# Performance work log

Hardware: AMD Instinct MI355X
Metric: run time of the kernel (lower is better)

Reference implementation:

```python
"""Hybrid chunk-causal streaming-encoder layer (Hymba-style parallel head groups).

Per layer (macaron):
  x = x + 1/2 * SwiGLU_1(RMSNorm(x))
  h = RMSNorm(x); one combined input projection -> [q | k | v | rnn_x | rnn_gate]
      group A: differential attention (4 heads, two softmax maps per head, QK-norm,
               partial rotary on first quarter of each 64-d map head, block-causal chunk mask)
      group B: Griffin recurrent branch (causal depthwise conv width 4 -> RG-LRU, gelu gate)
  x = x + W_out [A_out | B_out]
  x = x + 1/2 * SwiGLU_2(RMSNorm(x))

Inputs:  x (BATCH, SEQ, D_MODEL) float32, positions (BATCH, SEQ) int32, per-layer params
         stacked with a leading DEPTH axis.
Output:  (BATCH, SEQ, D_MODEL).
"""
import math
import jax, jax.numpy as jnp
from jax import lax

D_MODEL = 1024
BATCH = 16
SEQ = 2048
DEPTH = 1

CHUNK = 64
Q_BLOCK = 128
D_MIX = D_MODEL
N_DIFF_HEADS = 4
DIFF_HEAD_DIM = 64
DIFF_V_DIM = 2 * DIFF_HEAD_DIM
D_ATTN = N_DIFF_HEADS * DIFF_V_DIM
D_RNN = D_MIX - D_ATTN
N_RNN_BLOCKS = 8
RNN_BLOCK = D_RNN // N_RNN_BLOCKS
CONV_WIDTH = 4
RG_C = 8.0
ROPE_THETA = 500000.0
ROPE_DIM = DIFF_HEAD_DIM // 4
D_FF = 2816
D_IN_PROJ = 3 * D_ATTN + 2 * D_RNN
EPS = 1e-6
NEG_INF = -1e30


def rms_norm(x, g):
    xf = x.astype(jnp.float32)
    y = xf * lax.rsqrt(jnp.mean(xf * xf, axis=-1, keepdims=True) + EPS)
    return (y * g.astype(jnp.float32)).astype(x.dtype)


def swiglu_ffn(h, w_in, w_out):
    gu = h @ w_in
    g, u = jnp.split(gu, 2, axis=-1)
    return (jax.nn.silu(g) * u) @ w_out


def rope_tables(positions):
    inv_freq = ROPE_THETA ** (-jnp.arange(0, ROPE_DIM, 2, dtype=jnp.float32) / ROPE_DIM)
    ang = positions.astype(jnp.float32)[..., None] * inv_freq
    return jnp.cos(ang)[:, :, None, None, :], jnp.sin(ang)[:, :, None, None, :]


def apply_partial_rope(x, cos, sin):
    xf = x.astype(jnp.float32)
    half = ROPE_DIM // 2
    x1, x2, rest = xf[..., :half], xf[..., half:ROPE_DIM], xf[..., ROPE_DIM:]
    out = jnp.concatenate([x1 * cos - x2 * sin, x2 * cos + x1 * sin, rest], axis=-1)
    return out.astype(x.dtype)


def diff_attention(q, k, v, cos, sin, q_norm, k_norm, lam, subln_norm, lambda_init):
    B, S, _ = q.shape
    q = q.reshape(B, S, N_DIFF_HEADS, 2, DIFF_HEAD_DIM)
    k = k.reshape(B, S, N_DIFF_HEADS, 2, DIFF_HEAD_DIM)
    v = v.reshape(B, S, N_DIFF_HEADS, DIFF_V_DIM)
    q = apply_partial_rope(rms_norm(q, q_norm), cos, sin)
    k = apply_partial_rope(rms_norm(k, k_norm), cos, sin)
    scale = DIFF_HEAD_DIM ** -0.5
    q = q.transpose(0, 2, 3, 1, 4) * scale
    k = k.transpose(0, 2, 3, 1, 4)
    v = v.transpose(0, 2, 1, 3)
    outs = []
    for blk in range(S // Q_BLOCK):
        q0 = blk * Q_BLOCK
        q1 = q0 + Q_BLOCK
        s = jnp.einsum('bhmqd,bhmkd->bhmqk', q[:, :, :, q0:q1], k[:, :, :, :q1]).astype(jnp.float32)
        q_chunk = (q0 + jnp.arange(Q_BLOCK)) // CHUNK
        k_chunk = jnp.arange(q1) // CHUNK
        mask = k_chunk[None, :] <= q_chunk[:, None]
        s = jnp.where(mask, s, NEG_INF)
        p = jax.nn.softmax(s, axis=-1)
        a = p[:, :, 0] - lam * p[:, :, 1]
        outs.append(jnp.einsum('bhqk,bhkd->bhqd', a.astype(v.dtype), v[:, :, :q1]))
    o = jnp.concatenate(outs, axis=2)
    o = rms_norm(o, subln_norm) * (1.0 - lambda_init)
    return o.transpose(0, 2, 1, 3).reshape(B, S, D_ATTN)


def _linear_combine(e1, e2):
    a1, b1 = e1
    a2, b2 = e2
    return a1 * a2, a2 * b1 + b2


def rg_lru_branch(xr, gate, conv_w, conv_b, w_a, b_a, w_x, b_x, a_param):
    B, S, _ = xr.shape
    xc = lax.conv_general_dilated(
        xr, conv_w[:, None, :], window_strides=(1,), padding=[(CONV_WIDTH - 1, 0)],
        dimension_numbers=('NWC', 'WIO', 'NWC'), feature_group_count=D_RNN) + conv_b
    xb = xc.reshape(B, S, N_RNN_BLOCKS, RNN_BLOCK)
    r = jax.nn.sigmoid((jnp.einsum('bsnc,ncd->bsnd', xb, w_a).reshape(B, S, D_RNN) + b_a).astype(jnp.float32))
    i = jax.nn.sigmoid((jnp.einsum('bsnc,ncd->bsnd', xb, w_x).reshape(B, S, D_RNN) + b_x).astype(jnp.float32))
    log_a = -RG_C * r * jax.nn.softplus(-a_param.astype(jnp.float32))
    a = jnp.exp(log_a)
    mult = jnp.sqrt(-jnp.expm1(2.0 * log_a))
    b = mult * i * xc.astype(jnp.float32)
    _, h = lax.associative_scan(_linear_combine, (a, b), axis=1)
    y = h * jax.nn.gelu(gate.astype(jnp.float32), approximate=True)
    return y.astype(xr.dtype)


def setup_inputs(seed: int = 0) -> dict:
    key = jax.random.key(seed)
    ks = jax.random.split(key, 26)
    f32 = jnp.float32

    def nrm(k, shape, scale):
        return jax.random.normal(k, shape, f32) * scale

    def gain(k, shape):
        return 1.0 + 0.05 * jax.random.normal(k, shape, f32)

    x = jax.random.normal(ks[0], (BATCH, SEQ, D_MODEL), f32)
    start = jax.random.randint(ks[1], (BATCH, 1), 0, 8 * SEQ, dtype=jnp.int32)
    positions = start + jnp.arange(SEQ, dtype=jnp.int32)[None, :]
    a_init = jax.random.uniform(ks[21], (DEPTH, D_RNN), f32, 0.9, 0.999)
    return {
        "x": x,
        "positions": positions,
        "ffn1_norm": gain(ks[2], (DEPTH, D_MODEL)),
        "ffn1_w_in": nrm(ks[3], (DEPTH, D_MODEL, 2 * D_FF), D_MODEL ** -0.5),
        "ffn1_w_out": nrm(ks[4], (DEPTH, D_FF, D_MODEL), D_FF ** -0.5),
        "mix_norm": gain(ks[5], (DEPTH, D_MODEL)),
        "w_in_proj": nrm(ks[6], (DEPTH, D_MODEL, D_IN_PROJ), D_MODEL ** -0.5),
        "q_norm": gain(ks[7], (DEPTH, DIFF_HEAD_DIM)),
        "k_norm": gain(ks[8], (DEPTH, DIFF_HEAD_DIM)),
        "lambda_q1": nrm(ks[9], (DEPTH, DIFF_HEAD_DIM), 0.1),
        "lambda_k1": nrm(ks[10], (DEPTH, DIFF_HEAD_DIM), 0.1),
        "lambda_q2": nrm(ks[11], (DEPTH, DIFF_HEAD_DIM), 0.1),
        "lambda_k2": nrm(ks[12], (DEPTH, DIFF_HEAD_DIM), 0.1),
        "subln_norm": gain(ks[13], (DEPTH, DIFF_V_DIM)),
        "conv_w": nrm(ks[14], (DEPTH, CONV_WIDTH, D_RNN), CONV_WIDTH ** -0.5),
        "conv_b": nrm(ks[15], (DEPTH, D_RNN), 0.01),
        "rg_w_a": nrm(ks[16], (DEPTH, N_RNN_BLOCKS, RNN_BLOCK, RNN_BLOCK), RNN_BLOCK ** -0.5),
        "rg_b_a": nrm(ks[17], (DEPTH, D_RNN), 0.01),
        "rg_w_x": nrm(ks[18], (DEPTH, N_RNN_BLOCKS, RNN_BLOCK, RNN_BLOCK), RNN_BLOCK ** -0.5),
        "rg_b_x": nrm(ks[19], (DEPTH, D_RNN), 0.01),
        "rg_a_param": jnp.log(a_init) - jnp.log1p(-a_init),
        "w_out_proj": nrm(ks[20], (DEPTH, D_MIX, D_MODEL), D_MIX ** -0.5),
        "ffn2_norm": gain(ks[22], (DEPTH, D_MODEL)),
        "ffn2_w_in": nrm(ks[23], (DEPTH, D_MODEL, 2 * D_FF), D_MODEL ** -0.5),
        "ffn2_w_out": nrm(ks[24], (DEPTH, D_FF, D_MODEL), D_FF ** -0.5),
    }


def reference(x, positions, ffn1_norm, ffn1_w_in, ffn1_w_out, mix_norm, w_in_proj,
              q_norm, k_norm, lambda_q1, lambda_k1, lambda_q2, lambda_k2, subln_norm,
              conv_w, conv_b, rg_w_a, rg_b_a, rg_w_x, rg_b_x, rg_a_param, w_out_proj,
              ffn2_norm, ffn2_w_in, ffn2_w_out):
    cos, sin = rope_tables(positions)
    for l in range(DEPTH):
        lambda_init = 0.8 - 0.6 * math.exp(-0.3 * l)
        x = x + 0.5 * swiglu_ffn(rms_norm(x, ffn1_norm[l]), ffn1_w_in[l], ffn1_w_out[l])
        h = rms_norm(x, mix_norm[l])
        proj = h @ w_in_proj[l]
        q, k, v, xr, gate = jnp.split(
            proj, [D_ATTN, 2 * D_ATTN, 3 * D_ATTN, 3 * D_ATTN + D_RNN], axis=-1)
        lam = (jnp.exp(jnp.sum(lambda_q1[l].astype(jnp.float32) * lambda_k1[l].astype(jnp.float32)))
               - jnp.exp(jnp.sum(lambda_q2[l].astype(jnp.float32) * lambda_k2[l].astype(jnp.float32)))
               + lambda_init)
        y_attn = diff_attention(q, k, v, cos, sin, q_norm[l], k_norm[l], lam,
                                subln_norm[l], lambda_init)
        y_rnn = rg_lru_branch(xr, gate, conv_w[l], conv_b[l], rg_w_a[l], rg_b_a[l],
                              rg_w_x[l], rg_b_x[l], rg_a_param[l])
        x = x + jnp.concatenate([y_attn, y_rnn], axis=-1) @ w_out_proj[l]
        x = x + 0.5 * swiglu_ffn(rms_norm(x, ffn2_norm[l]), ffn2_w_in[l], ffn2_w_out[l])
    return x
```

## Files before the change

kernel.hip:

```cpp
#include <hip/hip_runtime.h>
#include <hip/hip_cooperative_groups.h>
#include <cstdio>
#include <cstdint>
#include <cmath>
namespace cg = cooperative_groups;

constexpr int DM = 1024, BATCH = 16, SEQ = 2048, MTOK = BATCH * SEQ;
constexpr int DFF = 2816, NFF = 2 * DFF, DATTN = 512, DRNN = 512, NPROJ = 2560;
constexpr int PQ = DFF;
constexpr float EPS = 1e-6f;
constexpr float LAMBDA_INIT = 0.2f;

typedef unsigned short bf16;
#define LAS __attribute__((address_space(3)))
typedef unsigned v4u __attribute__((ext_vector_type(4)));
typedef float v4f __attribute__((ext_vector_type(4)));

__device__ __forceinline__ unsigned f2bf(float f) { unsigned u = __builtin_bit_cast(unsigned, f); return (u + 0x7fffu + ((u >> 16) & 1u)) >> 16; }
typedef float f32x2_h __attribute__((ext_vector_type(2))); typedef __bf16 bf16x2_h __attribute__((ext_vector_type(2)));
__device__ __forceinline__ unsigned pk2(float lo, float hi) { const f32x2_h v = {lo, hi}; return __builtin_bit_cast(unsigned, __builtin_convertvector(v, bf16x2_h)); }
__device__ __forceinline__ float bf2f(bf16 h) { return __builtin_bit_cast(float, (unsigned)h << 16); }
__device__ __forceinline__ float wave_sum(float v) {
#pragma unroll
    for (int o = 1; o < 64; o <<= 1) v += __shfl_xor(v, o);
// ... 236 lines not shown
            PG8_STAGE(PG8_SB(0, 1), b2 + hstep, voffB);
            PG8_WAIT_V(6); PG8_BAR; PG8_MMA(1, 1, At, B1); PG8_BAR;
            PG8_LDB(B0, 1, 0); PG8_SCHED; PG8_LDA(At, 1, 0); PG8_STAGE(PG8_SA(0, 1), a2 + hstep, voffA);
            PG8_WAIT_L(8); PG8_BAR; PG8_WAIT_L(0); PG8_MMA(0, 0, At, B0); PG8_BAR; PG8_SCHED;
            PG8_LDB(B1, 1, 1); PG8_STAGE(PG8_SB(1, 0), b3, voffB);
            PG8_BAR; PG8_WAIT_L(0); PG8_MMA(0, 1, At, B1); PG8_BAR;
            PG8_LDA(At, 1, 1); PG8_STAGE(PG8_SA(1, 0), a3, voffA);
            PG8_BAR; PG8_WAIT_L(0); PG8_MMA(1, 0, At, B0); PG8_BAR; PG8_SCHED;
            PG8_STAGE(PG8_SB(1, 1), b3 + hstep, voffB);
            PG8_WAIT_V(6); PG8_BAR; PG8_MMA(1, 1, At, B1); PG8_BAR;
            }
        }
        if constexpr (ALIGN_EPI) { if (wr == 0) PG8_BAR; }
        if constexpr (!Epi::AFTER_DRAIN) { E(acc, cur, wr, wc, fr, fq); S.done(cur); }
        if (!has_next) break;
#pragma unroll
        for (int a = 0; a < 2; ++a)
#pragma unroll
            for (int b = 0; b < 2; ++b)
#pragma unroll
                for (int m = 0; m < 4; ++m)
#pragma unroll
                    for (int n = 0; n < 2; ++n) acc[a][b][m][n] = (f32x4){0.f, 0.f, 0.f, 0.f};
        cur = nxt; cA = nA; cB = nB; ++ui;
        if constexpr (ALIGN_EPI) { if (wr == 1) PG8_BAR; }
    }
    PG8_WAIT_V(0);
    if constexpr (!ALIGN_EPI) { if (wr == 0) PG8_BAR; }
    PG8_BAR;
    if constexpr (Epi::AFTER_DRAIN) { E.fused(acc, cur, wr, wc, fr, fq, lds, wid, lane); S.done(cur); }
#undef PG8_SA
#undef PG8_SB
#undef PG8_STAGE
#undef PG8_LDA
#undef PG8_LDB
#undef PG8_MMA
#undef PG8_WAIT_V
#undef PG8_WAIT_L
#undef PG8_BAR
#undef PG8_SCHED
}
}

#ifndef ATT_PROBE
#define ATT_PROBE 0
#endif
namespace attn {
using bf16x8 = __attribute__((ext_vector_type(8))) short;
using s16x4 = __attribute__((ext_vector_type(4))) short;
using f32x16 = __attribute__((ext_vector_type(16))) float;
using u32x4 = __attribute__((ext_vector_type(4))) unsigned;
typedef short v4i16_t __attribute__((ext_vector_type(4)));
typedef __attribute__((address_space(3))) const char* lds_cptr;
constexpr int SLOTB = 32768, NSLOT = 4, LDS_WS = NSLOT * SLOTB + 2048  , LDS_X = 0  , LDS_STG = 65536  ;
__device__ __forceinline__ int crow(int r, int hi) { return (r & 3) + 8 * (r >> 2) + 4 * hi; }
__device__ __forceinline__ void glds16(const void* gsrc, unsigned lds_dst) { unsigned keep;
    asm volatile("s_mov_b32 %0, m0\n\ts_mov_b32 m0, %2\n\ts_nop 0\n\tglobal_load_lds_dwordx4 %1, off\n\ts_mov_b32 m0, %0" : "=&s"(keep) : "v"(gsrc), "s"(lds_dst) : "memory"); }
typedef float f32x2_t __attribute__((ext_vector_type(2))); typedef __bf16 bf16x2_t __attribute__((ext_vector_type(2)));
__device__ __forceinline__ unsigned cvtpk(float lo, float hi) { f32x2_t v = {lo, hi}; bf16x2_t b = __builtin_convertvector(v, bf16x2_t); return __builtin_bit_cast(unsigned, b); }
__device__ __forceinline__ s16x4 vtr(lds_cptr p) { return __builtin_bit_cast(s16x4, __builtin_amdgcn_ds_read_tr16_b64_v4i16((__attribute__((address_space(3))) v4i16_t*)p)); }
#define ATT_WAIT_BAR(N) asm volatile("s_waitcnt vmcnt(" #N ") lgkmcnt(0)\n\ts_barrier" ::: "memory")

__device__ __forceinline__ void attn_unit(int b, int h, int cc, const bf16* Q, const bf16* __restrict__ K, const bf16* __restrict__ V, bf16* Y, float lam, float negm_s, const float* subln, LAS unsigned char* lds) {
    const int tid = threadIdx.x, lane = tid & 63, r32 = lane & 31, hi = lane >> 5; const int wid = __builtin_amdgcn_readfirstlane(tid >> 6);
    const int qg = wid & 3, map = wid >> 2;
    const size_t rowbase = (size_t)b * SEQ; const int q0 = 128 * cc;
    const bf16* Qw = Q + (rowbase + q0 + 32 * qg) * PQ + h * 128 + map * 64;
    const bf16* Kh = K + rowbase * PQ + h * 128; const bf16* Vh = V + rowbase * PQ + h * 128;
    const unsigned lds0 = (unsigned)(uintptr_t)lds;
    const lds_cptr lds3 = (lds_cptr)lds;
    LAS float* wsf = (LAS float*)(lds + LDS_WS) + wid * 64;
    const int NT = 2 * cc + 2, my_nt = 2 * cc + (qg >> 1) + 1;
    const bf16* ksrc0 = Kh + (size_t)lane * PQ + wid * 8; const bf16* ksrc1 = ksrc0 + 64;
    const bf16* vsrc0 = Vh + (size_t)(16 * (wid & 3) + (lane >> 2)) * PQ + (wid >> 2) * 32 + (lane & 3) * 8; const bf16* vsrc1 = vsrc0 + 64;
    const unsigned kdst = lds0 + wid * 1024, vdst = lds0 + 16384 + wid * 1024;
#define ATT_DMA(t, slot) do { const size_t to_ = (size_t)(t) * 64 * PQ; const unsigned sl_ = (unsigned)(slot); \
        glds16(ksrc0 + to_, (unsigned)__builtin_amdgcn_readfirstlane(kdst + sl_)); glds16(ksrc1 + to_, (unsigned)__builtin_amdgcn_readfirstlane(kdst + sl_ + 8192u)); \
        glds16(vsrc0 + to_, (unsigned)__builtin_amdgcn_readfirstlane(vdst + sl_)); glds16(vsrc1 + to_, (unsigned)__builtin_amdgcn_readfirstlane(vdst + sl_ + 8192u)); } while (0)
    ATT_DMA(0, 0); ATT_DMA(1, SLOTB);
    bf16x8 qr[4];
#pragma unroll
    for (int s = 0; s < 4; ++s) qr[s] = *reinterpret_cast<const bf16x8*>(&Qw[(size_t)r32 * PQ + s * 16 + hi * 8]);
    f32x16 o[4]; o[0] = f32x16{}; o[1] = f32x16{}; o[2] = f32x16{}; o[3] = f32x16{};
    f32x16 negm; float nm_ = negm_s; asm volatile("" : "+v"(nm_));
#pragma unroll
    for (int r = 0; r < 16; ++r) negm[r] = nm_;
    asm volatile("" : "+v"(negm));
    float l_reg = 0.f;
    const lds_cptr kp0 = lds3 + map * 8192 + hi * 1024 + r32 * 16;
    const lds_cptr vp0 = lds3 + 16384 + ((lane >> 4) & 1) * 32 + (lane & 3) * 8 + (4 * hi + ((lane & 15) >> 2)) * 64;
    int slot = 0;
#define ATT_VLOAD(VF, KS) do { _Pragma("unroll") for (int db = 0; db < 4; ++db) { const s16x4 vlo = vtr(vp + db * 4096 + (KS) * 1024), vhi = vtr(vp + db * 4096 + (KS) * 1024 + 512); \
                VF[db] = (bf16x8){vlo[0], vlo[1], vlo[2], vlo[3], vhi[0], vhi[1], vhi[2], vhi[3]}; } } while (0)
#define ATT_EXPK(P, B, W) do { _Pragma("unroll") for (int r = 0; r < 8; ++r) { P[(B) + r] = __builtin_amdgcn_exp2f(P[(B) + r]); sacc += P[(B) + r]; } \
                W = (u32x4){cvtpk(P[(B)], P[(B) + 1]), cvtpk(P[(B) + 2], P[(B) + 3]), cvtpk(P[(B) + 4], P[(B) + 5]), cvtpk(P[(B) + 6], P[(B) + 7])}; } while (0)
#define ATT_PVK(VF, W) do { _Pragma("unroll") for (int db = 0; db < 4; ++db) o[db] = __builtin_amdgcn_mfma_f32_32x32x16_bf16(__builtin_bit_cast(bf16x8, W), VF[db], o[db], 0, 0, 0); } while (0)
#define ATT_TILE(slot_, DMA_STMT) do { \
            const lds_cptr kp = kp0 + slot_; const lds_cptr vp = vp0 + slot_; \
            bf16x8 kf[8]; \
            _Pragma("unroll") \
            for (int s = 0; s < 4; ++s) { kf[2 * s] = *(const __attribute__((address_space(3))) bf16x8*)(kp + s * 2048); kf[2 * s + 1] = *(const __attribute__((address_space(3))) bf16x8*)(kp + s * 2048 + 512); } \
            f32x16 p0 = __builtin_amdgcn_mfma_f32_32x32x16_bf16(kf[0], qr[0], negm, 0, 0, 0), p1 = __builtin_amdgcn_mfma_f32_32x32x16_bf16(kf[1], qr[0], negm, 0, 0, 0); \
            _Pragma("unroll") \
            for (int s = 1; s < 4; ++s) { p0 = __builtin_amdgcn_mfma_f32_32x32x16_bf16(kf[2 * s], qr[s], p0, 0, 0, 0); p1 = __builtin_amdgcn_mfma_f32_32x32x16_bf16(kf[2 * s + 1], qr[s], p1, 0, 0, 0); } \
            bf16x8 vfa[4], vfb[4]; u32x4 pwa, pwb; float sacc = 0.f; \
            __builtin_amdgcn_sched_barrier(0); \
            ATT_VLOAD(vfa, 0); \
            DMA_STMT; \
            __builtin_amdgcn_sched_barrier(0); \
            ATT_EXPK(p0, 0, pwa); \
            ATT_VLOAD(vfb, 1); __builtin_amdgcn_sched_barrier(0); \
            ATT_PVK(vfa, pwa); ATT_EXPK(p0, 8, pwb); __builtin_amdgcn_sched_barrier(0); \
            ATT_VLOAD(vfa, 2); __builtin_amdgcn_sched_barrier(0); \
            ATT_PVK(vfb, pwb); ATT_EXPK(p1, 0, pwa); __builtin_amdgcn_sched_barrier(0); \
            ATT_VLOAD(vfb, 3); __builtin_amdgcn_sched_barrier(0); \
            ATT_PVK(vfa, pwa); ATT_EXPK(p1, 8, pwb); __builtin_amdgcn_sched_barrier(0); \
            ATT_PVK(vfb, pwb); \
            l_reg += sacc; \
        } while (0)
    for (int t = 0; t < NT; t += 2) {
        ATT_WAIT_BAR(0);
        const int sa = slot, sb = slot + SLOTB, sc_ = (slot + 2 * SLOTB) & (NSLOT * SLOTB - 1), sd = (slot + 3 * SLOTB) & (NSLOT * SLOTB - 1);
        ATT_TILE(sa, do { if (t + 2 < NT) { ATT_DMA(t + 2, sc_); ATT_DMA(t + 3, sd); } } while (0));
        if (t + 1 < my_nt) ATT_TILE(sb, do { } while (0));
        slot = sc_;
    }
#undef ATT_TILE
#undef ATT_VLOAD
#undef ATT_EXPK
#undef ATT_PVK
    int lane_e = lane; asm volatile("" : "+v"(lane_e));
    const int r32e = lane_e & 31, hie = lane_e >> 5;
    l_reg += __shfl_xor(l_reg, 32);
    const float scl = (map == 0 ? 1.0f : lam) / l_reg;
    if (hie == 0) wsf[r32e] = scl;
    asm volatile("s_waitcnt lgkmcnt(0)" ::: "memory");
    float sc[16];
#pragma unroll
    for (int r = 0; r < 16; ++r) sc[r] = wsf[crow(r, hie)];
#pragma unroll
    for (int db = 0; db < 4; ++db)
#pragma unroll
        for (int r = 0; r < 16; ++r) o[db][r] *= sc[r];
    ATT_WAIT_BAR(0);
    LAS float* xb = (LAS float*)(lds + LDS_X) + qg * 4096;
    if (map == 1) {
#pragma unroll
        for (int db = 0; db < 4; ++db)
#pragma unroll
            for (int r = 0; r < 16; ++r) xb[(db * 16 + r) * 64 + lane_e] = o[db][r];
    }
    ATT_WAIT_BAR(0);
    if (map == 0) {
        float ss[16];
#pragma unroll
        for (int r = 0; r < 16; ++r) ss[r] = 0.f;
#pragma unroll
        for (int db = 0; db < 4; ++db)
#pragma unroll
            for (int r = 0; r < 16; ++r) { o[db][r] -= xb[(db * 16 + r) * 64 + lane_e]; ss[r] += o[db][r] * o[db][r]; }
#pragma unroll
        for (int r = 0; r < 16; ++r) {
#pragma unroll
            for (int m = 1; m < 32; m <<= 1) ss[r] += __shfl_xor(ss[r], m);
            ss[r] = (1.0f - LAMBDA_INIT) / sqrtf(ss[r] * (1.0f / 128.0f) + EPS); }
        LAS bf16* stg = (LAS bf16*)(lds + LDS_STG) + qg * 4096;
#pragma unroll
        for (int db = 0; db < 4; ++db) { const float gsub = subln[32 * db + r32e];
#pragma unroll
            for (int r = 0; r < 16; ++r) stg[crow(r, hie) * 128 + 32 * db + r32e] = (bf16)f2bf(o[db][r] * ss[r] * gsub); }
        asm volatile("s_waitcnt lgkmcnt(0)" ::: "memory");
        bf16* Yw = Y + (rowbase + q0 + 32 * qg) * DM + h * 128;
#pragma unroll
        for (int i = 0; i < 8; ++i) { const int id = i * 64 + lane_e, row = id >> 4, ch = id & 15;
            const u32x4 v = *(const LAS u32x4*)(stg + row * 128 + ch * 8); *(u32x4*)(Yw + (size_t)row * DM + ch * 8) = v; }
    }
    ATT_WAIT_BAR(0);
#undef ATT_DMA
}
#undef ATT_WAIT_BAR
}

namespace rnn {
// ... 180 lines not shown
            const unsigned tg = og / nx;
            if (og + 1u == (tg + 1u) * nx) xb_add(&bar[XB_TOPGEN], 1u);
            else XB_SPIN(xb_ld(&bar[XB_TOPGEN]) == tg, bar);
            __builtin_amdgcn_fence(__ATOMIC_ACQUIRE, "agent");
            xb_add(&bar[XB_XGEN(b.x)], 1u);
            asm volatile("s_waitcnt vmcnt(0)" ::: "memory");
        } else {
            XB_SPIN(xb_ld(&bar[XB_XGEN(b.x)]) == gen, bar);
            __builtin_amdgcn_fence(__ATOMIC_ACQUIRE, "agent");
            asm volatile("s_waitcnt vmcnt(0)" ::: "memory");
        }
    }
    __syncthreads();
}

#define XL_SUB(j)   (3520 + 64 * (j))
#define XL_GEN(j)   (4544 + 64 * (j))
#define XL_TABLE    6144
__device__ __forceinline__ void xcd_local_barrier(const XcdBarrier& b) {
    asm volatile("s_waitcnt vmcnt(0)" ::: "memory");
    __syncthreads();
    if (threadIdx.x == 0) {
        unsigned* bar = b.bar;
        __builtin_amdgcn_s_waitcnt(0);
        const unsigned nloc = b.st[0];
        const unsigned old = xb_add(&bar[XL_SUB(b.x)], 1u);
        const unsigned gen = old / nloc;
        if (old + 1u == (gen + 1u) * nloc) xb_add(&bar[XL_GEN(b.x)], 1u);
        else XB_SPIN(xb_ld(&bar[XL_GEN(b.x)]) == gen, bar);
        __builtin_amdgcn_fence(__ATOMIC_ACQUIRE, "agent");
        asm volatile("s_waitcnt vmcnt(0)" ::: "memory");
    }
    __syncthreads();
}

#define XG_SUB(g)   (6400 + 16 * (g))
#define XG_GEN(g)   (7424 + 16 * (g))
__device__ __forceinline__ void panel_group_barrier(const XcdBarrier& b, unsigned grp) {
    asm volatile("s_waitcnt vmcnt(0)" ::: "memory");
    __syncthreads();
    if (threadIdx.x == 0) {
        unsigned* bar = b.bar;
        __builtin_amdgcn_s_waitcnt(0);
        const unsigned old = xb_add(&bar[XG_SUB(grp)], 1u);
        const unsigned gen = old >> 2;
        if ((old & 3u) == 3u) xb_add(&bar[XG_GEN(grp)], 1u);
        else XB_SPIN(xb_ld(&bar[XG_GEN(grp)]) == gen, bar);
        __builtin_amdgcn_fence(__ATOMIC_ACQUIRE, "agent");
        asm volatile("s_waitcnt vmcnt(0)" ::: "memory");
    }
    __syncthreads();
}

__device__ __forceinline__ int srcblk(int mode, int nb) {
    if (mode == 1) { const int t = nb >> 3, bj = (nb >> 2) & 1, jb = nb & 3; return bj * 88 + 4 * t + jb; }
    if (mode == 2) { if (nb < 32) { const int t = nb >> 3, bj = (nb >> 2) & 1, wc = nb & 3; return 8 * t + 2 * wc + bj; } return nb; }
    return nb;
}
__device__ __forceinline__ void transpose_item(const float* W, int K, int N, const float* gain, bf16* WT, int mode, LAS float* scr, int item, int lane) {
    const int nblk = N / 32, kb = item / nblk, nb = item % nblk, k0 = 64 * kb, n0d = 32 * nb, n0s = 32 * srcblk(mode, nb);
    const int k0d = (mode == 3) ? (21 - (kb >> 1)) * 128 + 64 * (kb & 1) : k0;
#pragma unroll
    for (int i = 0; i < 8; ++i) { const int kk = 8 * i + (lane >> 3), cc = 4 * (lane & 7);
        const v4f w = __builtin_nontemporal_load((const v4f*)(W + (size_t)(k0 + kk) * N + n0s + cc)); const float gk = gain ? gain[k0 + kk] : 1.0f;
        scr[kk * 33 + cc] = w.x * gk; scr[kk * 33 + cc + 1] = w.y * gk; scr[kk * 33 + cc + 2] = w.z * gk; scr[kk * 33 + cc + 3] = w.w * gk; }
    asm volatile("s_waitcnt lgkmcnt(0)" ::: "memory");
    const int c = lane & 7;
    const bool qkmap = (mode == 2) && nb < 32 && ((nb >> 2) & 1) == 0;
#pragma unroll
    for (int j = 0; j < 4; ++j) { const int n = (lane >> 3) + 8 * j; const int ncol = (qkmap && n < 16) ? 4 * (n >> 3) + 8 * ((n >> 2) & 1) + (n & 3) : n; const LAS float* s = scr + (8 * c) * 33 + ncol;
        v4u o; o.x = pk2(s[0 * 33], s[1 * 33]); o.y = pk2(s[2 * 33], s[3 * 33]); o.z = pk2(s[4 * 33], s[5 * 33]); o.w = pk2(s[6 * 33], s[7 * 33]);
        *(v4u*)(WT + (size_t)(n0d + n) * K + k0d + 8 * c) = o; }
    asm volatile("s_waitcnt lgkmcnt(0)" ::: "memory");
}
__device__ __forceinline__ void xprep_row(const float* xrow, bf16* orow, float* ssrow, int lane) {
    const v4f* xr = (const v4f*)xrow + lane;
    v4f v[4]; float s = 0.f;
#pragma unroll
    for (int j = 0; j < 4; ++j) { v[j] = __builtin_nontemporal_load(xr + 64 * j); s += (v[j].x * v[j].x + v[j].y * v[j].y) + (v[j].z * v[j].z + v[j].w * v[j].w); }
    s = wave_sum(s);
    unsigned long long* o8 = (unsigned long long*)orow + lane;
#pragma unroll
    for (int j = 0; j < 4; ++j) o8[64 * j] = (unsigned long long)pk2(v[j].x, v[j].y) | ((unsigned long long)pk2(v[j].z, v[j].w) << 32);
    if (lane < 16) ssrow[lane] = lane == 0 ? s : 0.f;
}

struct Args {
    const float* in[25]; float* out; unsigned char* ws; float invf[8]; int ph_lo, ph_hi;
};
constexpr int NWAVES = 8, NTHREADS = 512;
constexpr int RING_BYTES = 131072, MISC_OFF = RING_BYTES + 256, LDS_BYTES = 147456;
constexpr int CW_BAR = 4096;
constexpr size_t CTL_ZERO_BYTES = 65536;

__device__ __forceinline__ void p0_rows_all(const Args& a, int tid);
__device__ __forceinline__ void p0_prologue(const Args& a, LAS unsigned char* lds, int tid) {
    const int lane = tid & 63, wave = tid >> 6;
    LAS float* scr = (LAS float*)(lds + wave * 16384);
    const int gw = blockIdx.x * NWAVES + wave, NGW = gridDim.x * NWAVES;
    unsigned char* ws = a.ws;
    constexpr int I1 = (DM / 64) * (NFF / 32), I2 = (DFF / 64) * (DM / 32), I3 = (DM / 64) * (NPROJ / 32), I4 = (DM / 64) * (DM / 32);
    constexpr int NIT = 2 * I1 + 2 * I2 + I3 + I4;
    for (int it = gw; it < NIT; it += NGW) {
        int r = it;
        if (r < I1) { transpose_item(a.in[3], DM, NFF, a.in[2], (bf16*)(ws + WS_W1T), 1, scr, r, lane); continue; } r -= I1;
        if (r < I1) { transpose_item(a.in[23], DM, NFF, a.in[22], (bf16*)(ws + WS_W5T), 1, scr, r, lane); continue; } r -= I1;
        if (r < I2) { transpose_item(a.in[4], DFF, DM, nullptr, (bf16*)(ws + WS_W2T), 3, scr, r, lane); continue; } r -= I2;
        if (r < I2) { transpose_item(a.in[24], DFF, DM, nullptr, (bf16*)(ws + WS_W6T), 3, scr, r, lane); continue; } r -= I2;
        if (r < I3) { transpose_item(a.in[6], DM, NPROJ, a.in[5], (bf16*)(ws + WS_W3T), 2, scr, r, lane); continue; } r -= I3;
        transpose_item(a.in[21], DM, DM, nullptr, (bf16*)(ws + WS_W4T), 0, scr, r, lane);
    }
    if (gridDim.x != 256) p0_rows_all(a, tid);
}
__device__ __forceinline__ void p0_rows_all(const Args& a, int tid) {
    const int lane = tid & 63, wave = tid >> 6; const int gw = blockIdx.x * NWAVES + wave, NGW = gridDim.x * NWAVES; unsigned char* ws = a.ws;
    const float* x = a.in[0];
    for (int m = gw; m < MTOK; m += NGW) xprep_row(x + (size_t)m * DM, (bf16*)(ws + WS_XB) + (size_t)m * DM, (float*)(ws + WS_SS) + (size_t)m * 16, lane);
    float* tab = (float*)(ws + WS_ROPE); const int* pos = (const int*)a.in[1];
    for (int i = blockIdx.x * NTHREADS + tid; i < MTOK * 8; i += gridDim.x * NTHREADS) {
        const int row = i >> 3, j = i & 7;
        const float ang = (float)pos[row] * a.invf[j];
        tab[row * 16 + j] = (float)cos((double)ang); tab[row * 16 + 8 + j] = (float)sin((double)ang);
    }
}
__device__ __forceinline__ void p0_rows_own(const Args& a, int tid) {
    const int lane = tid & 63, wave = tid >> 6; unsigned char* ws = a.ws;
    const int xl = (int)blockIdx.x & 7, jg = ((int)blockIdx.x >> 3) & 7, m4 = (int)blockIdx.x >> 6, pA = 16 * xl + jg, pB = pA + 8;
    const float* x = a.in[0];
    for (int i = 0; i < 16; ++i) { const int r = m4 * 8 + wave + 32 * i, m = (r < 256 ? pA : pB) * 256 + (r & 255);
        xprep_row(x + (size_t)m * DM, (bf16*)(ws + WS_XB) + (size_t)m * DM, (float*)(ws + WS_SS) + (size_t)m * 16, lane); }
    float* tab = (float*)(ws + WS_ROPE); const int* pos = (const int*)a.in[1];
    for (int e = m4 * NTHREADS + tid; e < 512 * 8; e += 4 * NTHREADS) {
        const int r = e >> 3, j = e & 7, row = (r < 256 ? pA : pB) * 256 + (r & 255);
        const float ang = (float)pos[row] * a.invf[j];
        tab[row * 16 + j] = (float)cos((double)ang); tab[row * 16 + 8 + j] = (float)sin((double)ang);
    }
}

constexpr int RTAB_OFF = RING_BYTES + 1024;
__device__ __forceinline__ int rinv_prepass(const float* ss, const pg8::StaticOrder& S, LAS unsigned char* lds, int tid) {
    pg8::Unit u; int n = 0; while (S.next(n, u)) ++n;
    if (n == 0) return 0;
    S.next(0, u); const int pmA = u.pm; S.next(n - 1, u); const int pmB = u.pm;
    LAS float* rtab = (LAS float*)(lds + RTAB_OFF);
    const size_t row = (size_t)((tid >> 8) ? pmB : pmA) * 256 + (tid & 255);
    rtab[tid] = rinv_of(ss, row);
    __syncthreads();
    return pmA;
}
struct RevOrder : pg8::StaticOrder {
    int n;
    __device__ void init_rev(int M, int N, int G_, int c_) { init(M, N, G_, c_); pg8::Unit u; n = 0; while (pg8::StaticOrder::next(n, u)) ++n; }
    __device__ bool next(int i, pg8::Unit& u) const { return i < n ? pg8::StaticOrder::next(n - 1 - i, u) : false; }
};
#ifndef PG8_ALIGN
#define PG8_ALIGN true
#endif
#ifndef PG8_SP2
#define PG8_SP2 true
#endif
__global__ void __launch_bounds__(NTHREADS, 2) mk_fwd(Args a) {
    extern __shared__ __attribute__((aligned(16))) unsigned char lds_raw[];
    cg::grid_group grid = cg::this_grid();
    LAS unsigned char* lds = (LAS unsigned char*)lds_raw;
    const int tid = threadIdx.x;
    unsigned char* ws = a.ws;
    const int lo = a.ph_lo, hi = a.ph_hi, G = gridDim.x;
    bf16 *W1T = (bf16*)(ws + WS_W1T), *W2T = (bf16*)(ws + WS_W2T), *W3T = (bf16*)(ws + WS_W3T), *W4T = (bf16*)(ws + WS_W4T), *W5T = (bf16*)(ws + WS_W5T), *W6T = (bf16*)(ws + WS_W6T);
    float* tab = (float*)(ws + WS_ROPE); float* ss0 = (float*)(ws + WS_SS); float* ss1 = ss0 + (size_t)MTOK * 16; float* ss2 = ss1 + (size_t)MTOK * 16;
    bf16 *XB = (bf16*)(ws + WS_XB), *Y = (bf16*)(ws + WS_Y), *ACT = (bf16*)(ws + WS_ACT);
    bf16 *Qb = ACT, *Kb = ACT + 512, *Vb = ACT + 1024, *XR = ACT + 1536, *GATE = ACT + 2048;
    float* out = a.out;
#ifndef PROBE_DUP
#define PROBE_DUP -1
#endif
#define REP(k) for (int rep_ = 0; rep_ < ((PROBE_DUP) == (k) ? 2 : 1); ++rep_)
#define REPSYNC() do { if (rep_) xcd_barrier(bar); } while (0)
#define IN(k) (lo <= (k) && (k) < hi)
    volatile LAS unsigned* MISC = (volatile LAS unsigned*)(lds + MISC_OFF);
    if (tid < 16) MISC[tid] = 0u;
    __syncthreads();
    XcdBarrier bar = xcd_barrier_post((unsigned*)(ws + WS_CTL) + CW_BAR, MISC + 8);
    if (tid == 0) __hip_atomic_store((unsigned*)(ws + WS_CTL) + CW_BAR + XL_TABLE + blockIdx.x, bar.x + 1u, __ATOMIC_RELAXED, __HIP_MEMORY_SCOPE_AGENT);
    const unsigned pgrp = ((unsigned)blockIdx.x & 7u) * 8u + (((unsigned)blockIdx.x >> 3) & 7u);
    bool local_ok = false;
#ifndef MK_LOCAL_SEAMS
#define MK_LOCAL_SEAMS 1
#endif
#ifndef MK_GROUP_SEAMS
#define MK_GROUP_SEAMS 1
#endif
#ifndef MK_CG_SEAM0
#define MK_CG_SEAM0 0
#endif
#define SEAM(k) do { if (IN(k) && IN((k) + 1)) { if (MK_CG_SEAM0 && (k) == 0) grid.sync(); else if (MK_LOCAL_SEAMS && local_ok && MK_GROUP_SEAMS && ((k) == 1 || (k) == 2 || (k) == 5 || (k) == 6)) panel_group_barrier(bar, pgrp); else if (MK_LOCAL_SEAMS && local_ok && (k) >= 1) xcd_local_barrier(bar); else xcd_barrier(bar); } } while (0)

    if (IN(0)) REP(0) { REPSYNC(); p0_prologue(a, lds, tid); }
    SEAM(0);
    if (MK_LOCAL_SEAMS && !MK_CG_SEAM0 && G == 256 && IN(0) && IN(1)) {
        const unsigned* tblx = (const unsigned*)(ws + WS_CTL) + CW_BAR + XL_TABLE;
        bool okt = true;
        if (tid < 256) { const unsigned mine = __hip_atomic_load(tblx + tid, __ATOMIC_RELAXED, __HIP_MEMORY_SCOPE_AGENT), lead = __hip_atomic_load(tblx + (tid & 7), __ATOMIC_RELAXED, __HIP_MEMORY_SCOPE_AGENT); okt = (mine == lead) && mine != 0u;
            if (tid < 8) { for (int j = 0; j < 8; ++j) if (j != tid && __hip_atomic_load(tblx + j, __ATOMIC_RELAXED, __HIP_MEMORY_SCOPE_AGENT) == mine) okt = false; } }
        local_ok = __syncthreads_and(okt ? 1 : 0) != 0;
    }
    if (G == 256 && IN(0)) {
        p0_rows_own(a, tid);
        if (IN(1)) { if (MK_LOCAL_SEAMS && local_ok && MK_GROUP_SEAMS) panel_group_barrier(bar, pgrp); else xcd_barrier(bar); }
    }
#ifdef PROBE_SYNCS
    for (int i_ = 0; i_ < PROBE_SYNCS; ++i_) xcd_barrier(bar);
#endif
    if (IN(1)) REP(1) { REPSYNC(); pg8::Gemm g{XB, W1T, MTOK, NFF, DM}; pg8::StaticOrder S; S.init(MTOK, NFF, G, (int)blockIdx.x);
        const int pmA = rinv_prepass(ss0, S, lds, tid); pg8::EpiSwiglu E{ACT, (const LAS float*)(lds + RTAB_OFF), pmA}; pg8::gemm_phase<pg8::EpiSwiglu, pg8::StaticOrder, PG8_ALIGN, PG8_SP2>(lds, g, S, E); }
    SEAM(1);
    if (IN(2)) REP(2) { REPSYNC(); pg8::Gemm g{ACT, W2T, MTOK, DM, DFF}; RevOrder S; S.init_rev(MTOK, DM, G, (int)blockIdx.x);
        pg8::EpiResid<true, true> E{nullptr, XB, nullptr, ss1, 0.5f}; pg8::gemm_phase<pg8::EpiResid<true, true>, RevOrder, PG8_ALIGN, PG8_SP2>(lds, g, S, E); }
    SEAM(2);
    if (IN(3)) REP(3) { REPSYNC(); pg8::Gemm g{XB, W3T, MTOK, NPROJ, DM}; pg8::StaticOrder S; S.init(MTOK, NPROJ, G, (int)blockIdx.x);
        const int pmA = rinv_prepass(ss1, S, lds, tid); pg8::EpiProj E{(const LAS float*)(lds + RTAB_OFF), pmA, tab, a.in[7], a.in[8], Qb, 0.125f * 1.4426950408889634f}; pg8::gemm_phase<pg8::EpiProj, pg8::StaticOrder, PG8_ALIGN, PG8_SP2>(lds, g, S, E); }
    if (IN(3) && IN(4)) {
        const int vcu0 = (G % 8 == 0) ? ((int)blockIdx.x % 8) * (G / 8) + (int)blockIdx.x / 8 : (int)blockIdx.x;
        if (vcu0 < BATCH * 16) rnn::rnn_consts((vcu0 >> 1) & 7, vcu0 & 1, a.in[14], a.in[15], a.in[16], a.in[17], a.in[18], a.in[19], a.in[20], lds);
        const int l64 = tid & 63;
        float d1 = a.in[9][l64] * a.in[10][l64], d2 = a.in[11][l64] * a.in[12][l64], gq = fabsf(a.in[7][l64]), gk = fabsf(a.in[8][l64]);
        d1 = wave_sum(d1); d2 = wave_sum(d2);
#pragma unroll
        for (int o_ = 1; o_ < 64; o_ <<= 1) { gq = fmaxf(gq, __shfl_xor(gq, o_)); gk = fmaxf(gk, __shfl_xor(gk, o_)); }
        if (tid == 0) { MISC[4] = __float_as_uint(expf(d1) - expf(d2) + LAMBDA_INIT); MISC[5] = __float_as_uint(-8.0f * gq * gk * 1.4426950408889634f); }
    }
    SEAM(3);
    if (IN(4)) {
        const int vcu = (G % 8 == 0) ? ((int)blockIdx.x % 8) * (G / 8) + (int)blockIdx.x / 8 : (int)blockIdx.x;
        if (lo > 3) { for (int u = vcu; u < BATCH * 16; u += G) rnn::rnn_unit<false>(u >> 4, (u >> 1) & 7, u & 1, XR, GATE, Y, a.in[14], a.in[15], a.in[16], a.in[17], a.in[18], a.in[19], a.in[20], lds);
            if (tid == 0) { MISC[4] = 0x7fc00000u; MISC[5] = 0x7fc00000u; } __syncthreads(); }
        else { if (vcu < BATCH * 16) rnn::rnn_unit<true>(vcu >> 4, (vcu >> 1) & 7, vcu & 1, XR, GATE, Y, a.in[14], a.in[15], a.in[16], a.in[17], a.in[18], a.in[19], a.in[20], lds);
            for (int u = vcu + G; u < BATCH * 16; u += G) rnn::rnn_unit<false>(u >> 4, (u >> 1) & 7, u & 1, XR, GATE, Y, a.in[14], a.in[15], a.in[16], a.in[17], a.in[18], a.in[19], a.in[20], lds); }
        const float lam = __uint_as_float(MISC[4]), negm_s = __uint_as_float(MISC[5]);
        REP(42) for (int v = vcu; v < 256; v += G) {
            const int bh = v >> 2, s = v & 3;
            for (int i = 0; i < 4; ++i) { const int cc = (i == 0) ? s : (i == 1) ? 7 - s : (i == 2) ? 8 + s : 15 - s;
                attn::attn_unit(bh >> 2, bh & 3, cc, Qb, Kb, Vb, Y, lam, negm_s, a.in[13], lds); }
        }
        __syncthreads();
    }
    SEAM(4);
    if (IN(5)) { pg8::Gemm g{Y, W4T, MTOK, DM, DM}; pg8::StaticOrder S; S.init(MTOK, DM, G, (int)blockIdx.x);
        pg8::EpiResid<true, true> E{nullptr, XB, nullptr, ss2, 1.0f}; pg8::gemm_phase<pg8::EpiResid<true, true>, pg8::StaticOrder, PG8_ALIGN, PG8_SP2>(lds, g, S, E); }
    SEAM(5);
    if (IN(6)) REP(6) { REPSYNC(); pg8::Gemm g{XB, W5T, MTOK, NFF, DM}; pg8::StaticOrder S; S.init(MTOK, NFF, G, (int)blockIdx.x);
        const int pmA = rinv_prepass(ss2, S, lds, tid); pg8::EpiSwiglu E{ACT, (const LAS float*)(lds + RTAB_OFF), pmA}; pg8::gemm_phase<pg8::EpiSwiglu, pg8::StaticOrder, PG8_ALIGN, PG8_SP2>(lds, g, S, E); }
    SEAM(6);
    if (IN(7)) { pg8::Gemm g{ACT, W6T, MTOK, DM, DFF}; RevOrder S; S.init_rev(MTOK, DM, G, (int)blockIdx.x);
        pg8::EpiResid<true, false> E{nullptr, XB, out, nullptr, 0.5f}; pg8::gemm_phase<pg8::EpiResid<true, false>, RevOrder, PG8_ALIGN, PG8_SP2>(lds, g, S, E); }
#undef IN
#undef SEAM
}

extern "C" void kernel_launch(void* const* d_in, const int* in_sizes, int n_in, void* d_out, int out_size, void* d_ws, size_t ws_size, hipStream_t stream) {
    static int grid_blocks = 0;
    if (grid_blocks == 0) {
        if (n_in != 25 || in_sizes[0] != MTOK * DM || out_size != MTOK * DM || ws_size < WS_END) { fprintf(stderr, "kernel_launch: unexpected shapes (n_in %d, ws %zu)\n", n_in, ws_size); grid_blocks = -1; return; }
        int dev = 0, cus = 0, per_cu = 0;
        if (hipGetDevice(&dev) != hipSuccess || hipDeviceGetAttribute(&cus, hipDeviceAttributeMultiprocessorCount, dev) != hipSuccess) { grid_blocks = -1; return; }
        if (hipFuncSetAttribute((const void*)mk_fwd, hipFuncAttributeMaxDynamicSharedMemorySize, LDS_BYTES) != hipSuccess) { fprintf(stderr, "kernel_launch: hipFuncSetAttribute failed\n"); grid_blocks = -1; return; }
        if (hipOccupancyMaxActiveBlocksPerMultiprocessor(&per_cu, (const void*)mk_fwd, NTHREADS, LDS_BYTES) != hipSuccess || per_cu < 1) { fprintf(stderr, "kernel_launch: occupancy query says %d blocks/CU\n", per_cu); grid_blocks = -1; return; }
        if (cus != 256) { fprintf(stderr, "kernel_launch: built for a 256-CU device (MI355X), found %d CUs; nothing launched\n", cus); grid_blocks = -1; return; }
// ... 14 lines not shown
```

Baseline: 1.330 ms.

## Split weight-transpose prologue with split barriers and single-tile attention pipeline

The weight-transpose prologue is split into two parts. Only the first rounds (the W1 transposes needed by the first GEMM) are waited on before GEMM1 starts. The remaining transposes are published through a separate split-arrive/wait barrier that is only awaited after GEMM1, so that work overlaps the first FFN GEMM instead of stalling the whole grid. Separately, the attention inner loop is changed from a two-tile-per-iteration scheme with 4 LDS slots to a one-tile loop with a 3-slot ring, prefetching the tile two steps ahead. This reduces LDS use and barrier granularity, at the cost of more barriers per tile and added correctness risk in the new barrier protocol.

Result: no change. 1.323 ms (-0.5%).

```diff
diff --git a/kernel.hip b/kernel.hip
--- a/kernel.hip
+++ b/kernel.hip
@@ -312,7 +312,7 @@
 using u32x4 = __attribute__((ext_vector_type(4))) unsigned;
 typedef short v4i16_t __attribute__((ext_vector_type(4)));
 typedef __attribute__((address_space(3))) const char* lds_cptr;
-constexpr int SLOTB = 32768, NSLOT = 4, LDS_WS = NSLOT * SLOTB + 2048  , LDS_X = 0  , LDS_STG = 65536  ;
+constexpr int SLOTB = 32768, NSLOT = 3, LDS_WS = NSLOT * SLOTB  , LDS_X = 0  , LDS_STG = 65536  ;
 __device__ __forceinline__ int crow(int r, int hi) { return (r & 3) + 8 * (r >> 2) + 4 * hi; }
 __device__ __forceinline__ void glds16(const void* gsrc, unsigned lds_dst) { unsigned keep;
     asm volatile("s_mov_b32 %0, m0\n\ts_mov_b32 m0, %2\n\ts_nop 0\n\tglobal_load_lds_dwordx4 %1, off\n\ts_mov_b32 m0, %0" : "=&s"(keep) : "v"(gsrc), "s"(lds_dst) : "memory"); }
@@ -350,45 +350,43 @@
     const lds_cptr kp0 = lds3 + map * 8192 + hi * 1024 + r32 * 16;
     const lds_cptr vp0 = lds3 + 16384 + ((lane >> 4) & 1) * 32 + (lane & 3) * 8 + (4 * hi + ((lane & 15) >> 2)) * 64;
     int slot = 0;
+    for (int t = 0; t < NT; ++t) {
+        if (t + 1 < NT) { ATT_WAIT_BAR(4); } else { ATT_WAIT_BAR(0); }
+        int s2 = slot + 2 * SLOTB; if (s2 >= NSLOT * SLOTB) s2 -= NSLOT * SLOTB;
+        if (t < my_nt) {
+            const lds_cptr kp = kp0 + slot; const lds_cptr vp = vp0 + slot;
+            bf16x8 kf[8];
+#pragma unroll
+            for (int s = 0; s < 4; ++s) { kf[2 * s] = *(const __attribute__((address_space(3))) bf16x8*)(kp + s * 2048); kf[2 * s + 1] = *(const __attribute__((address_space(3))) bf16x8*)(kp + s * 2048 + 512); }
+            f32x16 p0 = __builtin_amdgcn_mfma_f32_32x32x16_bf16(kf[0], qr[0], negm, 0, 0, 0), p1 = __builtin_amdgcn_mfma_f32_32x32x16_bf16(kf[1], qr[0], negm, 0, 0, 0);
+#pragma unroll
+            for (int s = 1; s < 4; ++s) { p0 = __builtin_amdgcn_mfma_f32_32x32x16_bf16(kf[2 * s], qr[s], p0, 0, 0, 0); p1 = __builtin_amdgcn_mfma_f32_32x32x16_bf16(kf[2 * s + 1], qr[s], p1, 0, 0, 0); }
 #define ATT_VLOAD(VF, KS) do { _Pragma("unroll") for (int db = 0; db < 4; ++db) { const s16x4 vlo = vtr(vp + db * 4096 + (KS) * 1024), vhi = vtr(vp + db * 4096 + (KS) * 1024 + 512); \
                 VF[db] = (bf16x8){vlo[0], vlo[1], vlo[2], vlo[3], vhi[0], vhi[1], vhi[2], vhi[3]}; } } while (0)
 #define ATT_EXPK(P, B, W) do { _Pragma("unroll") for (int r = 0; r < 8; ++r) { P[(B) + r] = __builtin_amdgcn_exp2f(P[(B) + r]); sacc += P[(B) + r]; } \
                 W = (u32x4){cvtpk(P[(B)], P[(B) + 1]), cvtpk(P[(B) + 2], P[(B) + 3]), cvtpk(P[(B) + 4], P[(B) + 5]), cvtpk(P[(B) + 6], P[(B) + 7])}; } while (0)
 #define ATT_PVK(VF, W) do { _Pragma("unroll") for (int db = 0; db < 4; ++db) o[db] = __builtin_amdgcn_mfma_f32_32x32x16_bf16(__builtin_bit_cast(bf16x8, W), VF[db], o[db], 0, 0, 0); } while (0)
-#define ATT_TILE(slot_, DMA_STMT) do { \
-            const lds_cptr kp = kp0 + slot_; const lds_cptr vp = vp0 + slot_; \
-            bf16x8 kf[8]; \
-            _Pragma("unroll") \
-            for (int s = 0; s < 4; ++s) { kf[2 * s] = *(const __attribute__((address_space(3))) bf16x8*)(kp + s * 2048); kf[2 * s + 1] = *(const __attribute__((address_space(3))) bf16x8*)(kp + s * 2048 + 512); } \
-            f32x16 p0 = __builtin_amdgcn_mfma_f32_32x32x16_bf16(kf[0], qr[0], negm, 0, 0, 0), p1 = __builtin_amdgcn_mfma_f32_32x32x16_bf16(kf[1], qr[0], negm, 0, 0, 0); \
-            _Pragma("unroll") \
-            for (int s = 1; s < 4; ++s) { p0 = __builtin_amdgcn_mfma_f32_32x32x16_bf16(kf[2 * s], qr[s], p0, 0, 0, 0); p1 = __builtin_amdgcn_mfma_f32_32x32x16_bf16(kf[2 * s + 1], qr[s], p1, 0, 0, 0); } \
-            bf16x8 vfa[4], vfb[4]; u32x4 pwa, pwb; float sacc = 0.f; \
-            __builtin_amdgcn_sched_barrier(0); \
-            ATT_VLOAD(vfa, 0); \
-            DMA_STMT; \
-            __builtin_amdgcn_sched_barrier(0); \
-            ATT_EXPK(p0, 0, pwa); \
-            ATT_VLOAD(vfb, 1); __builtin_amdgcn_sched_barrier(0); \
-            ATT_PVK(vfa, pwa); ATT_EXPK(p0, 8, pwb); __builtin_amdgcn_sched_barrier(0); \
-            ATT_VLOAD(vfa, 2); __builtin_amdgcn_sched_barrier(0); \
-            ATT_PVK(vfb, pwb); ATT_EXPK(p1, 0, pwa); __builtin_amdgcn_sched_barrier(0); \
-            ATT_VLOAD(vfb, 3); __builtin_amdgcn_sched_barrier(0); \
-            ATT_PVK(vfa, pwa); ATT_EXPK(p1, 8, pwb); __builtin_amdgcn_sched_barrier(0); \
-            ATT_PVK(vfb, pwb); \
-            l_reg += sacc; \
-        } while (0)
-    for (int t = 0; t < NT; t += 2) {
-        ATT_WAIT_BAR(0);
-        const int sa = slot, sb = slot + SLOTB, sc_ = (slot + 2 * SLOTB) & (NSLOT * SLOTB - 1), sd = (slot + 3 * SLOTB) & (NSLOT * SLOTB - 1);
-        ATT_TILE(sa, do { if (t + 2 < NT) { ATT_DMA(t + 2, sc_); ATT_DMA(t + 3, sd); } } while (0));
-        if (t + 1 < my_nt) ATT_TILE(sb, do { } while (0));
-        slot = sc_;
-    }
-#undef ATT_TILE
+            bf16x8 vfa[4], vfb[4]; u32x4 pwa, pwb; float sacc = 0.f;
+            __builtin_amdgcn_sched_barrier(0);
+            ATT_VLOAD(vfa, 0);
+            if (t + 2 < NT) ATT_DMA(t + 2, s2);
+            __builtin_amdgcn_sched_barrier(0);
+            ATT_EXPK(p0, 0, pwa);
+            ATT_VLOAD(vfb, 1); __builtin_amdgcn_sched_barrier(0);
+            ATT_PVK(vfa, pwa); ATT_EXPK(p0, 8, pwb); __builtin_amdgcn_sched_barrier(0);
+            ATT_VLOAD(vfa, 2); __builtin_amdgcn_sched_barrier(0);
+            ATT_PVK(vfb, pwb); ATT_EXPK(p1, 0, pwa); __builtin_amdgcn_sched_barrier(0);
+            ATT_VLOAD(vfb, 3); __builtin_amdgcn_sched_barrier(0);
+            ATT_PVK(vfa, pwa); ATT_EXPK(p1, 8, pwb); __builtin_amdgcn_sched_barrier(0);
+            ATT_PVK(vfb, pwb);
 #undef ATT_VLOAD
 #undef ATT_EXPK
 #undef ATT_PVK
+            l_reg += sacc;
+        }
+        else if (t + 2 < NT) ATT_DMA(t + 2, s2);
+        slot += SLOTB; if (slot == NSLOT * SLOTB) slot = 0;
+    }
     int lane_e = lane; asm volatile("" : "+v"(lane_e));
     const int r32e = lane_e & 31, hie = lane_e >> 5;
     l_reg += __shfl_xor(l_reg, 32);
@@ -675,6 +673,36 @@
     __syncthreads();
 }
 
+#define XS_SUB(s, j) (8704 + 1024 * (s) + 64 * (j))
+#define XS_TOP(s)    (10752 + 128 * (s))
+#define XS_FLAG(s)   (10752 + 128 * (s) + 64)
+__device__ __forceinline__ void xcd_split_arrive(const XcdBarrier& b, int set) {
+    asm volatile("s_waitcnt vmcnt(0)" ::: "memory");
+    __syncthreads();
+    if (threadIdx.x == 0) {
+        unsigned* bar = b.bar;
+        __builtin_amdgcn_s_waitcnt(0);
+        unsigned nloc = b.st[0], nx = b.st[1];
+        if (nloc == 0u) { xcd_barrier_complete(bar, b.x, nloc, nx); b.st[0] = nloc; b.st[1] = nx; }
+        const unsigned old = xb_add(&bar[XS_SUB(set, b.x)], 1u);
+        if (old + 1u == nloc) {
+            __builtin_amdgcn_fence(__ATOMIC_RELEASE, "agent");
+            asm volatile("s_waitcnt vmcnt(0)" ::: "memory");
+            const unsigned og = xb_add(&bar[XS_TOP(set)], 1u);
+            if (og + 1u == nx) xb_add(&bar[XS_FLAG(set)], 1u);
+        }
+    }
+    __syncthreads();
+}
+__device__ __forceinline__ void xcd_split_wait(const XcdBarrier& b, int set, int who) {
+    if ((int)threadIdx.x == who) {
+        unsigned* bar = b.bar;
+        XB_SPIN(xb_ld(&bar[XS_FLAG(set)]) == 0u, bar);
+        __builtin_amdgcn_fence(__ATOMIC_ACQUIRE, "agent");
+        asm volatile("s_waitcnt vmcnt(0)" ::: "memory");
+    }
+}
+
 __device__ __forceinline__ int srcblk(int mode, int nb) {
     if (mode == 1) { const int t = nb >> 3, bj = (nb >> 2) & 1, jb = nb & 3; return bj * 88 + 4 * t + jb; }
     if (mode == 2) { if (nb < 32) { const int t = nb >> 3, bj = (nb >> 2) & 1, wc = nb & 3; return 8 * t + 2 * wc + bj; } return nb; }
@@ -717,14 +745,14 @@
 constexpr size_t CTL_ZERO_BYTES = 65536;
 
 __device__ __forceinline__ void p0_rows_all(const Args& a, int tid);
-__device__ __forceinline__ void p0_prologue(const Args& a, LAS unsigned char* lds, int tid) {
+__device__ __forceinline__ void p0_prologue(const Args& a, LAS unsigned char* lds, int tid, int r_lo, int r_hi, bool rows_too) {
     const int lane = tid & 63, wave = tid >> 6;
     LAS float* scr = (LAS float*)(lds + wave * 16384);
     const int gw = blockIdx.x * NWAVES + wave, NGW = gridDim.x * NWAVES;
     unsigned char* ws = a.ws;
     constexpr int I1 = (DM / 64) * (NFF / 32), I2 = (DFF / 64) * (DM / 32), I3 = (DM / 64) * (NPROJ / 32), I4 = (DM / 64) * (DM / 32);
     constexpr int NIT = 2 * I1 + 2 * I2 + I3 + I4;
-    for (int it = gw; it < NIT; it += NGW) {
+    for (int it = gw + r_lo * NGW, rd = r_lo; it < NIT && rd < r_hi; it += NGW, ++rd) {
         int r = it;
         if (r < I1) { transpose_item(a.in[3], DM, NFF, a.in[2], (bf16*)(ws + WS_W1T), 1, scr, r, lane); continue; } r -= I1;
         if (r < I1) { transpose_item(a.in[23], DM, NFF, a.in[22], (bf16*)(ws + WS_W5T), 1, scr, r, lane); continue; } r -= I1;
@@ -733,7 +761,7 @@
         if (r < I3) { transpose_item(a.in[6], DM, NPROJ, a.in[5], (bf16*)(ws + WS_W3T), 2, scr, r, lane); continue; } r -= I3;
         transpose_item(a.in[21], DM, DM, nullptr, (bf16*)(ws + WS_W4T), 0, scr, r, lane);
     }
-    if (gridDim.x != 256) p0_rows_all(a, tid);
+    if (rows_too) p0_rows_all(a, tid);
 }
 __device__ __forceinline__ void p0_rows_all(const Args& a, int tid) {
     const int lane = tid & 63, wave = tid >> 6; const int gw = blockIdx.x * NWAVES + wave, NGW = gridDim.x * NWAVES; unsigned char* ws = a.ws;
@@ -806,6 +834,7 @@
     XcdBarrier bar = xcd_barrier_post((unsigned*)(ws + WS_CTL) + CW_BAR, MISC + 8);
     if (tid == 0) __hip_atomic_store((unsigned*)(ws + WS_CTL) + CW_BAR + XL_TABLE + blockIdx.x, bar.x + 1u, __ATOMIC_RELAXED, __HIP_MEMORY_SCOPE_AGENT);
     const unsigned pgrp = ((unsigned)blockIdx.x & 7u) * 8u + (((unsigned)blockIdx.x >> 3) & 7u);
+    bool split_b = false;
     bool local_ok = false;
 #ifndef MK_LOCAL_SEAMS
 #define MK_LOCAL_SEAMS 1
@@ -818,24 +847,33 @@
 #endif
 #define SEAM(k) do { if (IN(k) && IN((k) + 1)) { if (MK_CG_SEAM0 && (k) == 0) grid.sync(); else if (MK_LOCAL_SEAMS && local_ok && MK_GROUP_SEAMS && ((k) == 1 || (k) == 2 || (k) == 5 || (k) == 6)) panel_group_barrier(bar, pgrp); else if (MK_LOCAL_SEAMS && local_ok && (k) >= 1) xcd_local_barrier(bar); else xcd_barrier(bar); } } while (0)
 
-    if (IN(0)) REP(0) { REPSYNC(); p0_prologue(a, lds, tid); }
-    SEAM(0);
-    if (MK_LOCAL_SEAMS && !MK_CG_SEAM0 && G == 256 && IN(0) && IN(1)) {
-        const unsigned* tblx = (const unsigned*)(ws + WS_CTL) + CW_BAR + XL_TABLE;
-        bool okt = true;
-        if (tid < 256) { const unsigned mine = __hip_atomic_load(tblx + tid, __ATOMIC_RELAXED, __HIP_MEMORY_SCOPE_AGENT), lead = __hip_atomic_load(tblx + (tid & 7), __ATOMIC_RELAXED, __HIP_MEMORY_SCOPE_AGENT); okt = (mine == lead) && mine != 0u;
-            if (tid < 8) { for (int j = 0; j < 8; ++j) if (j != tid && __hip_atomic_load(tblx + j, __ATOMIC_RELAXED, __HIP_MEMORY_SCOPE_AGENT) == mine) okt = false; } }
-        local_ok = __syncthreads_and(okt ? 1 : 0) != 0;
-    }
-    if (G == 256 && IN(0)) {
+    if (G == 256 && lo == 0 && hi > 2 && !MK_CG_SEAM0) {
+        p0_prologue(a, lds, tid, 0, 2, false);
+        xcd_split_arrive(bar, 0);
         p0_rows_own(a, tid);
-        if (IN(1)) { if (MK_LOCAL_SEAMS && local_ok && MK_GROUP_SEAMS) panel_group_barrier(bar, pgrp); else xcd_barrier(bar); }
+        p0_prologue(a, lds, tid, 2, 1 << 20, false);
+        xcd_split_arrive(bar, 1);
+        xcd_split_wait(bar, 0, 0);
+        __syncthreads();
+        if (MK_LOCAL_SEAMS) {
+            const unsigned* tblx = (const unsigned*)(ws + WS_CTL) + CW_BAR + XL_TABLE;
+            bool okt = true;
+            if (tid < 256) { const unsigned mine = __hip_atomic_load(tblx + tid, __ATOMIC_RELAXED, __HIP_MEMORY_SCOPE_AGENT), lead = __hip_atomic_load(tblx + (tid & 7), __ATOMIC_RELAXED, __HIP_MEMORY_SCOPE_AGENT); okt = (mine == lead) && mine != 0u;
+                if (tid < 8) { for (int j = 0; j < 8; ++j) if (j != tid && __hip_atomic_load(tblx + j, __ATOMIC_RELAXED, __HIP_MEMORY_SCOPE_AGENT) == mine) okt = false; } }
+            local_ok = __syncthreads_and(okt ? 1 : 0) != 0;
+        }
+        if (MK_LOCAL_SEAMS && local_ok && MK_GROUP_SEAMS) panel_group_barrier(bar, pgrp); else xcd_barrier(bar);
+        split_b = true;
+    } else {
+        if (IN(0)) { p0_prologue(a, lds, tid, 0, 1 << 20, true); }
+        SEAM(0);
     }
 #ifdef PROBE_SYNCS
     for (int i_ = 0; i_ < PROBE_SYNCS; ++i_) xcd_barrier(bar);
 #endif
     if (IN(1)) REP(1) { REPSYNC(); pg8::Gemm g{XB, W1T, MTOK, NFF, DM}; pg8::StaticOrder S; S.init(MTOK, NFF, G, (int)blockIdx.x);
         const int pmA = rinv_prepass(ss0, S, lds, tid); pg8::EpiSwiglu E{ACT, (const LAS float*)(lds + RTAB_OFF), pmA}; pg8::gemm_phase<pg8::EpiSwiglu, pg8::StaticOrder, PG8_ALIGN, PG8_SP2>(lds, g, S, E); }
+    if (split_b) xcd_split_wait(bar, 1, 64);
     SEAM(1);
     if (IN(2)) REP(2) { REPSYNC(); pg8::Gemm g{ACT, W2T, MTOK, DM, DFF}; RevOrder S; S.init_rev(MTOK, DM, G, (int)blockIdx.x);
         pg8::EpiResid<true, true> E{nullptr, XB, nullptr, ss1, 0.5f}; pg8::gemm_phase<pg8::EpiResid<true, true>, RevOrder, PG8_ALIGN, PG8_SP2>(lds, g, S, E); }
```
